# Performance work log

Measured on AMD Instinct MI355X. Metric: run time of the kernel, lower is better.

The kernel has to match this reference:

```python
import jax, jax.numpy as jnp
from jax import lax

D_MODEL = 1024
BATCH = 32
SEQ = 256
DEPTH = 4
DEC_BATCH = 4
DEC_SEQ = 4096
PAST_LEN = 256

GRID_W = 64
N_MIXERS = 3
D_INNER = D_MODEL
RMS_EPS = 1e-6
RWKV_HEAD = 64
RWKV_HEADS = D_INNER // RWKV_HEAD
DECAY_LORA = 64
ICL_LORA = 64
GN_EPS = 64e-5
HEAD_DIM = 64
N_HEADS = D_INNER // HEAD_DIM
KV_HEADS = 4
Q_PER_KV = N_HEADS // KV_HEADS
ROPE_FREQS = HEAD_DIM // 4
ROPE_BASE = 10000.0
Q_BLOCK = 128
ATTN_IN_COLS = (N_HEADS + 2 * KV_HEADS) * HEAD_DIM + D_INNER
CONV_W = 3
N_LAYERS_A = (DEPTH + 2) // 3
N_LAYERS_B = (DEPTH + 1) // 3
N_LAYERS_C = DEPTH // 3


def rmsnorm(x, w):
    x32 = x.astype(jnp.float32)
    y = x32 * lax.rsqrt(jnp.mean(x32 * x32, axis=-1, keepdims=True) + RMS_EPS)
    return (y * w.astype(jnp.float32)).astype(x.dtype)


def neighbours(x):
    z = jnp.zeros_like(x[:, :1])
    prev = jnp.concatenate([z, x[:, :-1]], axis=1)
    nxt = jnp.concatenate([x[:, 1:], z], axis=1)
    return prev, nxt


def axial_rope_tables(rows):
    row = jnp.repeat(jnp.arange(rows), GRID_W)
    col = jnp.tile(jnp.arange(GRID_W), rows)
    inv = ROPE_BASE ** (-jnp.arange(ROPE_FREQS, dtype=jnp.float32) / ROPE_FREQS)
    ang = jnp.stack([row, col], axis=-1).astype(jnp.float32)[:, :, None] * inv
    return jnp.cos(ang), jnp.sin(ang)


def rope2d(x, cos, sin):
    xa = x.astype(jnp.float32).reshape(x.shape[:-1] + (2, 2, ROPE_FREQS))
    x1, x2 = xa[..., 0, :], xa[..., 1, :]
    c, s = cos[:, None], sin[:, None]
    out = jnp.stack([x1 * c - x2 * s, x2 * c + x1 * s], axis=-2)
    return out.reshape(x.shape).astype(x.dtype)


def block_attention(q, k, v):
    b, s = q.shape[:2]
    nb = s // Q_BLOCK
    qb = q.reshape(b, nb, Q_BLOCK, KV_HEADS, Q_PER_KV, HEAD_DIM).swapaxes(0, 1)
    scale = HEAD_DIM ** -0.5

    def one_block(qi):
        sc = jnp.einsum('bqkgd,btkd->bkgqt', qi, k).astype(jnp.float32) * scale
        pr = jax.nn.softmax(sc, axis=-1).astype(v.dtype)
        return jnp.einsum('bkgqt,btkd->bqkgd', pr, v)

    o = lax.map(one_block, qb)
    return o.swapaxes(0, 1).reshape(b, s, N_HEADS * HEAD_DIM)


def bidir_delta_scan(r, w, k, v, kk, a, s0):
    def orient(t):
        return jnp.concatenate([t[:, :, :1], jnp.flip(t[:, :, 1:], axis=1)], axis=2)

    xs = tuple(jnp.moveaxis(orient(t), 1, 0) for t in (r, w, k, v, kk, a))

    def step(S, inp):
        r_t, w_t, k_t, v_t, kk_t, a_t = inp
        sa = jnp.einsum('bdhvk,bdhk->bdhv', S, -kk_t)
        S = (S * w_t[..., None, :] + sa[..., None] * (kk_t * a_t)[..., None, :]
             + v_t[..., None] * k_t[..., None, :])
        return S, jnp.einsum('bdhvk,bdhk->bdhv', S, r_t)

    s_final, ys = lax.scan(step, s0, xs)
    return orient(jnp.moveaxis(ys, 0, 1)), s_final


def rwkv_mixer(h, p, j, s0):
    b, s, _ = h.shape
    prev, nxt = neighbours(h)
    xx = 0.5 * (prev + nxt) - h
    xs = h[:, :, None, :] + xx[:, :, None, :] * p['rwkv_mu'][j]
    rkvg = jnp.einsum('bsmd,mde->bsme', xs[:, :, :4], p['rwkv_w_in'][j])
    r, k, v, g = rkvg[:, :, 0], rkvg[:, :, 1], rkvg[:, :, 2], rkvg[:, :, 3]
    xw, xa = xs[:, :, 4], xs[:, :, 5]
    lw = p['rwkv_decay0'][j] + jnp.einsum(
        'bszr,zre->bsze', jnp.tanh(jnp.einsum('bsd,zdr->bszr', xw, p['rwkv_decay1'][j])), p['rwkv_decay2'][j])
    decay = jnp.exp(-jnp.exp(-jax.nn.softplus(-lw.astype(jnp.float32)) - 0.5))
    icl = jax.nn.sigmoid((p['rwkv_icl0'][j] + jnp.einsum(
        'bszr,zre->bsze', jnp.einsum('bsd,zdr->bszr', xa, p['rwkv_icl1'][j]), p['rwkv_icl2'][j])).astype(jnp.float32))

    def heads(t):
        return t.reshape(t.shape[:-1] + (RWKV_HEADS, RWKV_HEAD)).astype(jnp.float32)

    kk = heads(k * p['rwkv_k_k'][j])
    kk = kk / jnp.maximum(jnp.sqrt(jnp.sum(kk * kk, axis=-1, keepdims=True)), 1e-12)
    k_dir = k[:, :, None].astype(jnp.float32) * (1.0 + (icl - 1.0) * p['rwkv_k_a'][j].astype(jnp.float32))
    r_h, v_h, k_h, w_h, a_h = heads(r), heads(v), heads(k_dir), heads(decay), heads(icl)

    def two(t):
        return jnp.broadcast_to(t[:, :, None], (b, s, 2) + t.shape[2:])

    y, s_final = bidir_delta_scan(two(r_h), w_h, k_h, two(v_h), two(kk), a_h, s0)
    y = y.sum(axis=2)
    mu = jnp.mean(y, axis=-1, keepdims=True)
    var = jnp.mean(jnp.square(y - mu), axis=-1, keepdims=True)
    y = ((y - mu) * lax.rsqrt(var + GN_EPS)).reshape(b, s, D_INNER)
    y = y * p['rwkv_gn_w'][j].astype(jnp.float32) + p['rwkv_gn_b'][j].astype(jnp.float32)
    bonus = (jnp.sum(r_h[:, :, None] * k_h * p['rwkv_r_k'][j].astype(jnp.float32), axis=-1, keepdims=True)
             * v_h[:, :, None]).sum(axis=2).reshape(b, s, D_INNER)
    out = ((y + bonus) * jax.nn.silu(g.astype(jnp.float32))).astype(h.dtype)
    return out @ p['rwkv_w_out'][j], s_final.astype(h.dtype)


def attn_qkvg(h, p, j):
    b, s, _ = h.shape
    nq, nk = N_HEADS * HEAD_DIM, KV_HEADS * HEAD_DIM
    proj = h @ p['attn_w_in'][j]
    q = rmsnorm(proj[..., :nq].reshape(b, s, N_HEADS, HEAD_DIM), p['attn_q_norm'][j])
    k = rmsnorm(proj[..., nq:nq + nk].reshape(b, s, KV_HEADS, HEAD_DIM), p['attn_k_norm'][j])
    v = proj[..., nq + nk:nq + 2 * nk].reshape(b, s, KV_HEADS, HEAD_DIM)
    g = proj[..., nq + 2 * nk:]
    return q, k, v, g


def attn_context(h, p, j):
    q, k, v, g = attn_qkvg(h, p, j)
    o = block_attention(q, k, v)
    return (o * jax.nn.silu(g)) @ p['attn_w_out'][j], (k, v)


def attn_latent(h, p, j, k_ctx, v_ctx, cos, sin):
    q, k, v, g = attn_qkvg(h, p, j)
    q, k = rope2d(q, cos, sin), rope2d(k, cos, sin)
    k_all = jnp.concatenate([k, k_ctx.astype(k.dtype)], axis=1)
    v_all = jnp.concatenate([v, v_ctx.astype(v.dtype)], axis=1)
    o = block_attention(q, k_all, v_all)
    return (o * jax.nn.silu(g)) @ p['attn_w_out'][j]


def conv_mixer(h, p, j):
    proj = h @ p['conv_w_in'][j]
    bg, cg, u, g = jnp.split(proj, 4, axis=-1)
    u = cg * u
    prev, nxt = neighbours(u)
    w = p['conv_w'][j]
    u = prev * w[0] + u * w[1] + nxt * w[2] + p['conv_b'][j]
    return (bg * u * jax.nn.silu(g)) @ p['conv_w_out'][j]


def sublayer(x, cond, p, i, mixer_fn):
    ada = jax.nn.silu(cond) @ p['w_ada'][i] + p['b_ada'][i]
    shift, scale, gate = jnp.split(ada[:, None, :], 3, axis=-1)
    h = rmsnorm(x, p['norm_pre'][i]) * (1.0 + scale) + shift
    m, extra = mixer_fn(h)
    return x + gate * rmsnorm(m, p['norm_post'][i]), extra


def setup_inputs(seed: int = 0) -> dict:
    key = jax.random.key(seed)
    ks = iter(jax.random.split(key, 64))
    D, E = D_MODEL, D_INNER

    def nrm(shape, scale):
        return jax.random.normal(next(ks), shape, jnp.float32) * scale

    def uni(shape):
        return jax.random.uniform(next(ks), shape, jnp.float32)

    return {
        'x_prompt': nrm((BATCH, SEQ, D), 1.0),
        'x_sample': nrm((DEC_BATCH, DEC_SEQ, D), 1.0),
        'state_rwkv': nrm((DEC_BATCH, N_LAYERS_A, 2, RWKV_HEADS, RWKV_HEAD, RWKV_HEAD), 0.3),
        'cache_k': nrm((DEC_BATCH, N_LAYERS_B, PAST_LEN, KV_HEADS, HEAD_DIM), 1.0),
        'cache_v': nrm((DEC_BATCH, N_LAYERS_B, PAST_LEN, KV_HEADS, HEAD_DIM), 1.0),
        'c': nrm((DEC_BATCH, D), 1.0),
        'c_ctx': nrm((D,), 1.0),
        'norm_pre': 1.0 + nrm((DEPTH, D), 0.02),
        'norm_post': 1.0 + nrm((DEPTH, D), 0.02),
        'w_ada': nrm((DEPTH, D, 3 * D), 0.5 * D ** -0.5),
        'b_ada': nrm((DEPTH, 3 * D), 0.02),
        'rwkv_mu': uni((N_LAYERS_A, 6, D)),
        'rwkv_w_in': nrm((N_LAYERS_A, 4, D, E), D ** -0.5),
        'rwkv_decay0': nrm((N_LAYERS_A, 2, E), 0.5),
        'rwkv_decay1': nrm((N_LAYERS_A, 2, D, DECAY_LORA), D ** -0.5),
        'rwkv_decay2': nrm((N_LAYERS_A, 2, DECAY_LORA, E), 0.3 * DECAY_LORA ** -0.5),
        'rwkv_icl0': nrm((N_LAYERS_A, 2, E), 0.5),
        'rwkv_icl1': nrm((N_LAYERS_A, 2, D, ICL_LORA), D ** -0.5),
        'rwkv_icl2': nrm((N_LAYERS_A, 2, ICL_LORA, E), 0.3 * ICL_LORA ** -0.5),
        'rwkv_k_k': 0.85 + nrm((N_LAYERS_A, E), 0.02),
        'rwkv_k_a': 1.0 + nrm((N_LAYERS_A, E), 0.02),
        'rwkv_r_k': nrm((N_LAYERS_A, RWKV_HEADS, RWKV_HEAD), 0.1),
        'rwkv_gn_w': 1.0 + nrm((N_LAYERS_A, E), 0.02),
        'rwkv_gn_b': nrm((N_LAYERS_A, E), 0.02),
        'rwkv_w_out': nrm((N_LAYERS_A, E, D), E ** -0.5),
        'attn_w_in': nrm((N_LAYERS_B, D, ATTN_IN_COLS), D ** -0.5),
        'attn_q_norm': 1.0 + nrm((N_LAYERS_B, HEAD_DIM), 0.02),
        'attn_k_norm': 1.0 + nrm((N_LAYERS_B, HEAD_DIM), 0.02),
        'attn_w_out': nrm((N_LAYERS_B, E, D), E ** -0.5),
        'conv_w_in': nrm((N_LAYERS_C, D, 4 * E), D ** -0.5),
        'conv_w': nrm((N_LAYERS_C, CONV_W, E), CONV_W ** -0.5),
        'conv_b': nrm((N_LAYERS_C, E), 0.02),
        'conv_w_out': nrm((N_LAYERS_C, E, D), E ** -0.5),
    }


def reference(x_prompt, x_sample, state_rwkv, cache_k, cache_v, c, c_ctx,
              norm_pre, norm_post, w_ada, b_ada,
              rwkv_mu, rwkv_w_in, rwkv_decay0, rwkv_decay1, rwkv_decay2,
              rwkv_icl0, rwkv_icl1, rwkv_icl2, rwkv_k_k, rwkv_k_a, rwkv_r_k,
              rwkv_gn_w, rwkv_gn_b, rwkv_w_out,
              attn_w_in, attn_q_norm, attn_k_norm, attn_w_out,
              conv_w_in, conv_w, conv_b, conv_w_out):
# ... rest of the reference not shown
```

## Files before the change

### kernel.hip

```cpp
#include <hip/hip_runtime.h>
#include <hip/hip_cooperative_groups.h>
#include <cstdio>
namespace cg = cooperative_groups;

typedef unsigned short bf16_t;
using bf16x8 = __attribute__((ext_vector_type(8))) short;
using f32x16 = __attribute__((ext_vector_type(16))) float;
using u32x4 = __attribute__((ext_vector_type(4))) unsigned;
using u32x2 = __attribute__((ext_vector_type(2))) unsigned;

#define NT 512
#ifndef REP_GEMM
#define REP_GEMM 1
#endif
#ifndef REP_SCAN
#define REP_SCAN 1
#endif
#ifndef REP_ATTN
#define REP_ATTN 1
#endif
#ifndef REP_SYNC
#define REP_SYNC 1
#endif
#define DI __device__ __forceinline__
#define MFMA32(a, b, c) __builtin_amdgcn_mfma_f32_32x32x16_bf16((a), (b), (c), 0, 0, 0)

struct P { const float* in[33]; float* out; unsigned char* ws; };

constexpr size_t WS_ADA = 0;
constexpr size_t WS_ROPE = 262144;
constexpr size_t WS_BON = 327680;
constexpr size_t WS_HID = WS_BON + 2097152;
constexpr size_t WS_W = WS_HID + 8388608;
constexpr size_t WS_SLOT = WS_W + 39845888;
constexpr size_t SLOT_ELEMS = (size_t)16384 * 1024;
constexpr int RW_IN0 = 0, RW_OUT0 = 4352, RW_STRIDE = 5376, AT_IN = 10752, AT_OUT = 13312, CV_IN = 14336, CV_OUT = 18432;
constexpr size_t OUT_YP = 0, OUT_YS = 8388608, OUT_ST = 25165824, OUT_CK = 33554432, OUT_CV = 35651584;
constexpr int LDS_BYTES = 135168 + 16;
constexpr size_t WS_BAR = 278528;

typedef __bf16 bf16x2_t __attribute__((ext_vector_type(2)));
typedef float f32x2_t __attribute__((ext_vector_type(2)));
DI unsigned pack2(float a, float b) { f32x2_t v = {a, b}; return __builtin_bit_cast(unsigned, __builtin_convertvector(v, bf16x2_t)); }
DI unsigned f2bf(float x) { return (unsigned)__builtin_bit_cast(unsigned short, (__bf16)x); }
DI float bflo(unsigned u) { return __uint_as_float(u << 16); }
DI float bfhi(unsigned u) { return __uint_as_float(u & 0xffff0000u); }
DI float bf1(bf16_t u) { return __uint_as_float(((unsigned)u) << 16); }

template <int CTRL> DI float dppf(float v) { return __int_as_float(__builtin_amdgcn_update_dpp(0, __float_as_int(v), CTRL, 0xF, 0xF, true)); }
DI float reduce16(float v) { v += dppf<0xB1>(v); v += dppf<0x4E>(v); v += dppf<0x141>(v); v += dppf<0x140>(v); return v; }
DI float wave_sum(float v) { v = reduce16(v); v += __shfl_xor(v, 16); v += __shfl_xor(v, 32); return v; }
DI float quad_sum(float v) { v += dppf<0xB1>(v); v += dppf<0x4E>(v); return v; }
DI float silu(float x) { return x / (1.f + __expf(-x)); }
DI int opq(int v) { asm volatile("" : "+s"(v)); return v; }
DI int otid() { int t = threadIdx.x; asm volatile("" : "+v"(t)); return t; }

DI void conv_tiles(const float* __restrict__ src, int N, bf16_t* __restrict__ dst, float* lds) {
  const int tid = otid();
  const int tilesN = N >> 6, ntiles = 16 * tilesN;
  for (int tile = blockIdx.x; tile < ntiles; tile += gridDim.x) {
    const int kt = tile / tilesN, nt = tile - kt * tilesN, k0 = kt * 64, n0 = nt * 64;
#pragma unroll
    for (int i = 0; i < 8; ++i) { const int k = (tid >> 6) + 8 * i, n = tid & 63; lds[k * 65 + n] = src[(size_t)(k0 + k) * N + n0 + n]; }
    __syncthreads();
    { const int n = tid >> 3, kc = (tid & 7) * 8; u32x4 o;
#pragma unroll
      for (int j = 0; j < 4; ++j) o[j] = pack2(lds[(kc + 2 * j) * 65 + n], lds[(kc + 2 * j + 1) * 65 + n]);
      *(u32x4*)(dst + (size_t)(n0 + n) * 1024 + k0 + kc) = o; }
    __syncthreads();
  }
}

DI void phase0(const P& p, unsigned char* ldsb) {
  float* lds = (float*)ldsb;
  const int tid = otid();
  bf16_t* W = (bf16_t*)(p.ws + WS_W);
#pragma unroll 1
  for (int e = 0; e < opq(22); ++e) {
    const float* src; int N, drow;
    if (e < 18) {
      const int j = e / 9, q = e - j * 9;
      if (q < 4) { src = p.in[12] + (size_t)(j * 4 + q) * 1048576; N = 1024; drow = RW_IN0 + j * RW_STRIDE + q * 1024; }
      else if (q < 6) { src = p.in[14] + (size_t)(j * 2 + q - 4) * 65536; N = 64; drow = RW_IN0 + j * RW_STRIDE + 4096 + (q - 4) * 64; }
      else if (q < 8) { src = p.in[17] + (size_t)(j * 2 + q - 6) * 65536; N = 64; drow = RW_IN0 + j * RW_STRIDE + 4224 + (q - 6) * 64; }
// ... 273 lines not shown
        bf16_t* vt = slots + 4 * SLOT_ELEMS + SLOT_ELEMS / 2 + ((size_t)(b * 4 + kvh) * 64) * Ltot + s;
#pragma unroll
        for (int d = 0; d < 64; ++d) { *vt = (bf16_t)f2bf(x[d]); vt += Ltot; asm volatile("" : "+v"(vt)); }
      } else {
        bf16_t* dg = slots + 3 * SLOT_ELEMS + (size_t)t * 1024 + (nt - 12) * 128 + hh * 64;
#pragma unroll
        for (int q = 0; q < 8; ++q) { u32x4 o; o[0] = pack2(x[8 * q], x[8 * q + 1]); o[1] = pack2(x[8 * q + 2], x[8 * q + 3]); o[2] = pack2(x[8 * q + 4], x[8 * q + 5]); o[3] = pack2(x[8 * q + 6], x[8 * q + 7]); *(u32x4*)(dg + 8 * q) = o; }
      }
    }
    __syncthreads();
  }
}

DI u32x4 cat8(const u32x2 lo, const u32x2 hi) { u32x4 v; v[0] = lo[0]; v[1] = lo[1]; v[2] = hi[0]; v[3] = hi[1]; return v; }
DI void phase_scan(const P& p, int g, int jl, unsigned char* lds) {
  const int tid = otid(), lane = tid & 63, wave = tid >> 6, r = lane & 31, h = lane >> 5;
  const int L = g ? 4096 : 256, B = g ? 4 : 32, nsc = L >> 5;
  float* sR = (float*)lds; float* sW = sR + 2048; float* sKD = sW + 2048; float* sKK = sKD + 2048; float* sKKA = sKK + 2048;
  bf16_t* sHW = (bf16_t*)(lds + 40960); bf16_t* sHA = (bf16_t*)(lds + 45568);
  bf16_t* oAL = (bf16_t*)(lds + 50176); bf16_t* oRH = (bf16_t*)(lds + 54784); bf16_t* oBE = (bf16_t*)(lds + 59392); bf16_t* oGA = (bf16_t*)(lds + 64000);
  bf16_t* oBEt = (bf16_t*)(lds + 68608); bf16_t* oGAt = (bf16_t*)(lds + 73728); bf16_t* oUt = (bf16_t*)(lds + 78848); bf16_t* oZt = (bf16_t*)(lds + 83968);
  float* Bm = (float*)(lds + 89088); float* RHS = (float*)(lds + 93696); float* lamC = (float*)(lds + 101888); float* sP = (float*)(lds + 102144);
  unsigned char* frag = lds + 104192;
  const bf16_t* slots = (const bf16_t*)(p.ws + WS_SLOT);
  const bf16_t* Rg = slots + 1 * SLOT_ELEMS; const bf16_t* Kg = slots + 2 * SLOT_ELEMS; const bf16_t* Vg = slots + 3 * SLOT_ELEMS;
  const bf16_t* hid = (const bf16_t*)(p.ws + WS_HID);
  float* bon = (float*)(p.ws + WS_BON);
  const int ntasks = B * 32;
  for (int task = blockIdx.x; task < ntasks; task += gridDim.x) {
    const int z = task & 1, head = (task >> 1) & 15, b = task >> 5;
    bf16_t* Yg = (bf16_t*)(p.ws + WS_SLOT) + (z ? 0 : 5) * SLOT_ELEMS;
    const int mat = (wave >> 1) & 1, ntt = wave & 1;
    unsigned char* lfr = lds + 110336 + (wave & 3) * 4096;
    if (wave < 4) {
      const float* W2 = (mat ? p.in[18] : p.in[15]) + (size_t)(jl * 2 + z) * 65536 + head * 64 + 32 * ntt + r;
#pragma unroll
      for (int kk = 0; kk < 4; ++kk) { u32x4 pk;
#pragma unroll
        for (int j = 0; j < 4; ++j) pk[j] = pack2(W2[(size_t)(16 * kk + 8 * h + 2 * j) * 1024], W2[(size_t)(16 * kk + 8 * h + 2 * j + 1) * 1024]);
        *(u32x4*)(lfr + (kk * 64 + lane) * 16) = pk; }
    }
    const float bias = (mat ? p.in[16] : p.in[13])[(jl * 2 + z) * 1024 + head * 64 + 32 * ntt + r];
    const float kkc = p.in[19][jl * 1024 + head * 64 + lane], kac = p.in[20][jl * 1024 + head * 64 + lane], rkc = p.in[21][jl * 1024 + head * 64 + lane];
    f32x16 st0, st1;
#pragma unroll
    for (int q = 0; q < 16; ++q) { st0[q] = 0.f; st1[q] = 0.f; }
    const size_t stbase = ((((size_t)(b * 2 + jl) * 2 + z) * 16 + head) * 64 + (32 * (wave & 1) + r)) * 64;
    if (g && wave < 2) {
#pragma unroll
      for (int gq = 0; gq < 4; ++gq) {
        const float4 s0 = *(const float4*)(p.in[2] + stbase + 8 * gq + 4 * h), s1 = *(const float4*)(p.in[2] + stbase + 32 + 8 * gq + 4 * h);
        st0[4 * gq] = s0.x; st0[4 * gq + 1] = s0.y; st0[4 * gq + 2] = s0.z; st0[4 * gq + 3] = s0.w;
        st1[4 * gq] = s1.x; st1[4 * gq + 1] = s1.y; st1[4 * gq + 2] = s1.z; st1[4 * gq + 3] = s1.w;
      }
    }
    u32x4 pre[3];
#define SCAN_LOAD(sc_)                                                                                    \
    _Pragma("unroll") for (int i = 0; i < 3; ++i) {                                                       \
      const int id = tid + 512 * i;                                                                       \
      if (id < 1280) {                                                                                    \
        const int arr = id >> 8, s = (id >> 3) & 31, cc = (id & 7) * 8;                                   \
        const int tl = z ? (L - 1 - ((sc_) * 32 + s)) : ((sc_) * 32 + s);                                 \
        const size_t tok = (size_t)b * L + tl;                                                            \
        if (arr < 3) pre[i] = *(const u32x4*)((arr == 0 ? Rg : (arr == 1 ? Kg : Vg)) + tok * 1024 + head * 64 + cc); \
        else pre[i] = *(const u32x4*)(hid + tok * 256 + (arr - 3) * 128 + z * 64 + cc);                   \
      }                                                                                                   \
    }
    SCAN_LOAD(0)
    for (int sc = 0; sc < nsc; ++sc) {
      {
      const int tid = otid(), lane = tid & 63, wave = tid >> 6, r = lane & 31, h = lane >> 5; (void)r; (void)h; (void)lane; (void)wave;
#pragma unroll
      for (int i = 0; i < 3; ++i) {
        const int id = tid + 512 * i;
        if (id < 1280) {
          const int arr = id >> 8, s = (id >> 3) & 31, cc = (id & 7) * 8;
          const u32x4 u = pre[i];
          if (arr < 2) { float* d = (arr == 0 ? sR : sKD) + s * 64 + cc;
            *(float4*)d = make_float4(bflo(u[0]), bfhi(u[0]), bflo(u[1]), bfhi(u[1])); *(float4*)(d + 4) = make_float4(bflo(u[2]), bfhi(u[2]), bflo(u[3]), bfhi(u[3])); }
          else if (arr == 2) {
#pragma unroll
            for (int j = 0; j < 4; ++j) { oUt[(cc + 2 * j) * 40 + s] = (bf16_t)(u[j] & 0xffffu); oUt[(cc + 2 * j + 1) * 40 + s] = (bf16_t)(u[j] >> 16); }
          } else *(u32x4*)((arr == 3 ? sHW : sHA) + s * 72 + cc) = u;
        }
      }
      }
      __syncthreads();
      if (sc + 1 < nsc) { SCAN_LOAD(sc + 1) }
      {
      const int tid = otid(), lane = tid & 63, wave = tid >> 6, r = lane & 31, h = lane >> 5; (void)r; (void)h; (void)lane; (void)wave;
      {
        f32x16 acc;
#pragma unroll
        for (int i = 0; i < 16; ++i) acc[i] = 0.f;
        const int mat = (wave >> 1) & 1, ntt = wave & 1, hi8 = wave >> 2;
        const bf16_t* sH = mat ? sHA : sHW;
#pragma unroll
        for (int kk = 0; kk < 4; ++kk) { const bf16x8 a = *(const bf16x8*)(sH + r * 72 + 16 * kk + 8 * h); const bf16x8 bw = *(const bf16x8*)(lfr + (kk * 64 + lane) * 16); acc = MFMA32(a, bw, acc); }
#pragma unroll
        for (int i = 0; i < 16; ++i) {
          if ((i >> 3) != hi8) continue;
          const int srow = (i & 3) + 8 * (i >> 2) + 4 * h, c = 32 * ntt + r;
          const float xv = acc[i] + bias;
          const float sg = __builtin_amdgcn_rcpf(1.f + __expf(-xv));
          if (mat == 0) sW[srow * 64 + c] = __expf(-0.60653065971263342f * sg);
          else sKKA[srow * 64 + c] = sg;
        }
      }
      }
      __syncthreads();
      {
      const int tid = otid(), lane = tid & 63, wave = tid >> 6, r = lane & 31, h = lane >> 5; (void)r; (void)h; (void)lane; (void)wave;
#pragma unroll
      for (int i = 0; i < 4; ++i) {
        const int s = wave + 8 * i; const int c = lane;
        const float kraw = sKD[s * 64 + c], a = sKKA[s * 64 + c], rr = sR[s * 64 + c];
        const float pk = kraw * kkc; const float ss = wave_sum(pk * pk);
        const float kk = pk * rsqrtf(fmaxf(ss, 1e-24f));
        const float kd = kraw * (1.f + (a - 1.f) * kac);
        const float bs = wave_sum(rr * kd * rkc);
        sKD[s * 64 + c] = kd; sKK[s * 64 + c] = kk; sKKA[s * 64 + c] = kk * a;
        if (c == 0) { const int tl = z ? (L - 1 - (sc * 32 + s)) : (sc * 32 + s); bon[(((size_t)b * L + tl) * 16 + head) * 2 + z] = bs; }
      }
      }
      __syncthreads();
      {
        const int k = lane, tq = wave;
        float wq[4];
#pragma unroll
        for (int j = 0; j < 4; ++j) wq[j] = sW[(4 * tq + j) * 64 + k];
        sP[tq * 64 + k] = (wq[0] * wq[1]) * (wq[2] * wq[3]);
        __syncthreads();
        float lam = 1.f;
#pragma unroll
        for (int q = 0; q < 7; ++q) { const float pq = sP[q * 64 + k]; lam *= (q < tq) ? pq : 1.f; }
        u32x2 bt, gt; float nb[4], gg[4];
#pragma unroll
        for (int j = 0; j < 4; ++j) {
          const int t = 4 * tq + j;
          const float lamp = lam; lam = lamp * wq[j];
          const float inv = __builtin_amdgcn_rcpf(lam);
          const float al = lamp * sKK[t * 64 + k], be = sKKA[t * 64 + k] * inv, ga = sKD[t * 64 + k] * inv, rh = lam * sR[t * 64 + k];
          oAL[t * 72 + k] = (bf16_t)f2bf(al); oRH[t * 72 + k] = (bf16_t)f2bf(rh); oBE[t * 72 + k] = (bf16_t)f2bf(be); oGA[t * 72 + k] = (bf16_t)f2bf(ga);
          nb[j] = -be; gg[j] = ga;
        }
        bt[0] = pack2(nb[0], nb[1]); bt[1] = pack2(nb[2], nb[3]); gt[0] = pack2(gg[0], gg[1]); gt[1] = pack2(gg[2], gg[3]);
        *(u32x2*)(oBEt + k * 40 + 4 * tq) = bt; *(u32x2*)(oGAt + k * 40 + 4 * tq) = gt;
        if (tq == 7) lamC[k] = lam;
      }
      __syncthreads();
      {
      const int tid = otid(), lane = tid & 63, wave = tid >> 6, r = lane & 31, h = lane >> 5; (void)r; (void)h; (void)lane; (void)wave;
      if (wave < 4) {
        const bf16_t* As = (wave & 1) ? oGA : oBE; const bf16_t* Bs = (wave < 2) ? oAL : oRH;
        f32x16 x;
#pragma unroll
        for (int q = 0; q < 16; ++q) x[q] = 0.f;
#pragma unroll
        for (int s = 0; s < 4; ++s) { const bf16x8 a = *(const bf16x8*)(As + r * 72 + 16 * s + 8 * h); const bf16x8 bb = *(const bf16x8*)(Bs + r * 72 + 16 * s + 8 * h); x = MFMA32(a, bb, x); }
#pragma unroll
        for (int q = 0; q < 16; ++q) { const int i = (q & 3) + 8 * (q >> 2) + 4 * h; const bool keep = (wave < 2) ? (i < r) : (i <= r); x[q] = keep ? x[q] : 0.f; }
        if (wave == 0) {
#pragma unroll
          for (int gq = 0; gq < 4; ++gq) *(float4*)(Bm + r * 36 + 8 * gq + 4 * h) = make_float4(x[4 * gq], x[4 * gq + 1], x[4 * gq + 2], x[4 * gq + 3]);
        } else {
          const float sg = (wave == 2) ? -1.f : 1.f;
#pragma unroll
          for (int s = 0; s < 2; ++s) { u32x4 pk;
#pragma unroll
            for (int j = 0; j < 4; ++j) pk[j] = pack2(sg * x[8 * s + 2 * j], sg * x[8 * s + 2 * j + 1]);
            *(u32x4*)(frag + (((wave - 1) * 2 + s) * 64 + lane) * 16) = pk; }
        }
      }
      }
      __syncthreads();
      f32x16 y0;
#pragma unroll
      for (int q = 0; q < 16; ++q) y0[q] = 0.f;
      const int vloc = 32 * (wave & 1) + r;
      if (wave < 2) {
        f32x16 a0;
#pragma unroll
        for (int q = 0; q < 16; ++q) a0[q] = 0.f;
#pragma unroll
        for (int kb = 0; kb < 2; ++kb)
#pragma unroll
          for (int s = 0; s < 2; ++s) {
            u32x4 pk;
#pragma unroll
            for (int j = 0; j < 4; ++j) pk[j] = kb ? pack2(st1[8 * s + 2 * j], st1[8 * s + 2 * j + 1]) : pack2(st0[8 * s + 2 * j], st0[8 * s + 2 * j + 1]);
            const bf16x8 sf = __builtin_bit_cast(bf16x8, pk);
            const int ko = 32 * kb + 16 * s + 4 * h;
            const u32x4 aa = cat8(*(const u32x2*)(oAL + r * 72 + ko), *(const u32x2*)(oAL + r * 72 + ko + 8));
            const u32x4 ar = cat8(*(const u32x2*)(oRH + r * 72 + ko), *(const u32x2*)(oRH + r * 72 + ko + 8));
            a0 = MFMA32(__builtin_bit_cast(bf16x8, aa), sf, a0);
            y0 = MFMA32(__builtin_bit_cast(bf16x8, ar), sf, y0);
          }
#pragma unroll
        for (int s = 0; s < 2; ++s) {
          const bf16x8 fg = *(const bf16x8*)(frag + ((0 * 2 + s) * 64 + lane) * 16);
          const bf16x8 fpg = *(const bf16x8*)(frag + ((2 * 2 + s) * 64 + lane) * 16);
          const u32x4 ub = cat8(*(const u32x2*)(oUt + vloc * 40 + 16 * s + 4 * h), *(const u32x2*)(oUt + vloc * 40 + 16 * s + 4 * h + 8));
          a0 = MFMA32(fg, __builtin_bit_cast(bf16x8, ub), a0);
          y0 = MFMA32(fpg, __builtin_bit_cast(bf16x8, ub), y0);
        }
#pragma unroll
        for (int q = 0; q < 16; ++q) RHS[((q & 3) + 8 * (q >> 2) + 4 * h) * 64 + vloc] = a0[q];
        float* park = sR + wave * 3072 + lane * 4;
#pragma unroll
        for (int gq = 0; gq < 4; ++gq) {
          *(float4*)(park + gq * 256) = make_float4(st0[4 * gq], st0[4 * gq + 1], st0[4 * gq + 2], st0[4 * gq + 3]);
          *(float4*)(park + 1024 + gq * 256) = make_float4(st1[4 * gq], st1[4 * gq + 1], st1[4 * gq + 2], st1[4 * gq + 3]);
          *(float4*)(park + 2048 + gq * 256) = make_float4(y0[4 * gq], y0[4 * gq + 1], y0[4 * gq + 2], y0[4 * gq + 3]);
        }
      }
      __syncthreads();
      {
      const int tid = otid(), lane = tid & 63, wave = tid >> 6, r = lane & 31, h = lane >> 5; (void)r; (void)h; (void)lane; (void)wave;
      if (wave < 2) {
        float zv[32];
        const __attribute__((address_space(3))) float* Bmo = (const __attribute__((address_space(3))) float*)Bm;
        const __attribute__((address_space(3))) float* RHo = (const __attribute__((address_space(3))) float*)(RHS + vloc);
        asm volatile("" : "+v"(Bmo), "+v"(RHo));
#pragma unroll
        for (int t = 0; t < 32; ++t) zv[t] = 0.f;
        float4 cb[8], nb8[8]; float crhs = RHo[0], nrhs = 0.f;
#pragma unroll
        for (int q = 0; q < 8; ++q) { cb[q] = make_float4(0.f, 0.f, 0.f, 0.f); nb8[q] = make_float4(0.f, 0.f, 0.f, 0.f); }
#pragma unroll
        for (int t = 0; t < 32; ++t) {
          if (t + 1 < 32) {
            nrhs = RHo[(t + 1) * 64];
#pragma unroll
            for (int i4 = 0; i4 < (t + 4) / 4; ++i4) { typedef float f4v __attribute__((ext_vector_type(4))); const f4v q4 = *(const __attribute__((address_space(3))) f4v*)(Bmo + (t + 1) * 36 + 4 * i4); nb8[i4] = make_float4(q4[0], q4[1], q4[2], q4[3]); }
          }
          float a0s = crhs, a1s = 0.f, a2s = 0.f, a3s = 0.f;
#pragma unroll
          for (int i4 = 0; i4 < (t + 3) / 4; ++i4) {
            a0s -= cb[i4].x * zv[4 * i4]; a1s -= cb[i4].y * zv[4 * i4 + 1]; a2s -= cb[i4].z * zv[4 * i4 + 2]; a3s -= cb[i4].w * zv[4 * i4 + 3];
          }
          zv[t] = (a0s + a1s) + (a2s + a3s);
          asm volatile("" : "+v"(zv[t]) :: "memory");
          crhs = nrhs;
#pragma unroll
          for (int i4 = 0; i4 < 8; ++i4) cb[i4] = nb8[i4];
        }
        if (h == 0) {
#pragma unroll
          for (int q = 0; q < 4; ++q) { u32x4 o;
#pragma unroll
            for (int j = 0; j < 4; ++j) o[j] = pack2(zv[8 * q + 2 * j], zv[8 * q + 2 * j + 1]);
            *(u32x4*)(oZt + vloc * 40 + 8 * q) = o; }
        }
      }
      }
      __syncthreads();
      {
      const int tid = otid(), lane = tid & 63, wave = tid >> 6, r = lane & 31, h = lane >> 5; (void)r; (void)h; (void)lane; (void)wave;
      if (wave < 2) {
        { const float* park = sR + wave * 3072 + lane * 4;
#pragma unroll
          for (int gq = 0; gq < 4; ++gq) {
            const float4 a = *(const float4*)(park + gq * 256), bq = *(const float4*)(park + 1024 + gq * 256), cq = *(const float4*)(park + 2048 + gq * 256);
            st0[4 * gq] = a.x; st0[4 * gq + 1] = a.y; st0[4 * gq + 2] = a.z; st0[4 * gq + 3] = a.w;
            st1[4 * gq] = bq.x; st1[4 * gq + 1] = bq.y; st1[4 * gq + 2] = bq.z; st1[4 * gq + 3] = bq.w;
            y0[4 * gq] = cq.x; y0[4 * gq + 1] = cq.y; y0[4 * gq + 2] = cq.z; y0[4 * gq + 3] = cq.w;
          } }
#pragma unroll
        for (int s = 0; s < 2; ++s) {
          const bf16x8 ub = *(const bf16x8*)(oUt + vloc * 40 + 16 * s + 8 * h), zb = *(const bf16x8*)(oZt + vloc * 40 + 16 * s + 8 * h);
          const bf16x8 g0 = *(const bf16x8*)(oGAt + r * 40 + 16 * s + 8 * h), g1 = *(const bf16x8*)(oGAt + (32 + r) * 40 + 16 * s + 8 * h);
          const bf16x8 b0 = *(const bf16x8*)(oBEt + r * 40 + 16 * s + 8 * h), b1 = *(const bf16x8*)(oBEt + (32 + r) * 40 + 16 * s + 8 * h);
          st0 = MFMA32(g0, ub, st0); st0 = MFMA32(b0, zb, st0);
          st1 = MFMA32(g1, ub, st1); st1 = MFMA32(b1, zb, st1);
          const bf16x8 fpb = *(const bf16x8*)(frag + ((1 * 2 + s) * 64 + lane) * 16);
          const u32x4 z8 = cat8(*(const u32x2*)(oZt + vloc * 40 + 16 * s + 4 * h), *(const u32x2*)(oZt + vloc * 40 + 16 * s + 4 * h + 8));
          y0 = MFMA32(fpb, __builtin_bit_cast(bf16x8, z8), y0);
        }
#pragma unroll
        for (int gq = 0; gq < 4; ++gq) {
          const float4 l0 = *(const float4*)(lamC + 8 * gq + 4 * h), l1 = *(const float4*)(lamC + 32 + 8 * gq + 4 * h);
          st0[4 * gq] *= l0.x; st0[4 * gq + 1] *= l0.y; st0[4 * gq + 2] *= l0.z; st0[4 * gq + 3] *= l0.w;
          st1[4 * gq] *= l1.x; st1[4 * gq + 1] *= l1.y; st1[4 * gq + 2] *= l1.z; st1[4 * gq + 3] *= l1.w;
        }
#pragma unroll
        for (int q = 0; q < 16; ++q) {
          const int t = (q & 3) + 8 * (q >> 2) + 4 * h; const int tl = z ? (L - 1 - (sc * 32 + t)) : (sc * 32 + t);
          Yg[((size_t)b * L + tl) * 1024 + head * 64 + vloc] = (bf16_t)f2bf(y0[q]);
        }
      }
      }
      __syncthreads();
    }
#undef SCAN_LOAD
    if (g == 0 && wave < 2) {
#pragma unroll
      for (int gq = 0; gq < 4; ++gq) {
        *(float4*)(p.out + OUT_ST + stbase + 8 * gq + 4 * h) = make_float4(st0[4 * gq], st0[4 * gq + 1], st0[4 * gq + 2], st0[4 * gq + 3]);
        *(float4*)(p.out + OUT_ST + stbase + 32 + 8 * gq + 4 * h) = make_float4(st1[4 * gq], st1[4 * gq + 1], st1[4 * gq + 2], st1[4 * gq + 3]);
      }
    }
    __syncthreads();
  }
}

DI void phase_rwkv_combine(const P& p, int g, int jl) {
  const int T = g ? 16384 : 8192;
  const int tid = otid(); const int lane = tid & 63, wave = tid >> 6;
  bf16_t* slots = (bf16_t*)(p.ws + WS_SLOT);
  const float* bon = (const float*)(p.ws + WS_BON);
  for (int t = blockIdx.x * 8 + wave; t < T; t += gridDim.x * 8) {
    const size_t o = (size_t)t * 1024 + 16 * lane; const int head = lane >> 2;
    float y[16], v[16], gg[16];
#pragma unroll
    for (int q = 0; q < 2; ++q) {
      const u32x4 a = *(const u32x4*)(slots + 5 * SLOT_ELEMS + o + 8 * q), bq = *(const u32x4*)(slots + 0 * SLOT_ELEMS + o + 8 * q);
      const u32x4 vq = *(const u32x4*)(slots + 3 * SLOT_ELEMS + o + 8 * q), gq = *(const u32x4*)(slots + 4 * SLOT_ELEMS + o + 8 * q);
#pragma unroll
      for (int i = 0; i < 4; ++i) { y[8 * q + 2 * i] = bflo(a[i]) + bflo(bq[i]); y[8 * q + 2 * i + 1] = bfhi(a[i]) + bfhi(bq[i]);
        v[8 * q + 2 * i] = bflo(vq[i]); v[8 * q + 2 * i + 1] = bfhi(vq[i]); gg[8 * q + 2 * i] = bflo(gq[i]); gg[8 * q + 2 * i + 1] = bfhi(gq[i]); }
    }
    float s = 0.f;
#pragma unroll
    for (int i = 0; i < 16; ++i) s += y[i];
    const float mean = quad_sum(s) * (1.f / 64.f);
    float vs = 0.f;
// ... 160 lines not shown
DI void xcd_barrier(const XcdBarrier& b) {
  asm volatile("s_waitcnt vmcnt(0)" ::: "memory");
  __syncthreads();
  if (threadIdx.x == 0) {
    unsigned* bar = b.bar;
    __builtin_amdgcn_s_waitcnt(0);
    unsigned nloc = b.st[0], nx = b.st[1];
    if (nloc == 0u) { xcd_barrier_complete(bar, b.x, nloc, nx); b.st[0] = nloc; b.st[1] = nx; }
    const unsigned old = xb_add(&bar[XB_XSUB(b.x)], 1u);
    const unsigned gen = old / nloc;
    if (old + 1u == (gen + 1u) * nloc) {
      __builtin_amdgcn_fence(__ATOMIC_RELEASE, "agent");
      asm volatile("s_waitcnt vmcnt(0)" ::: "memory");
      const unsigned og = xb_add(&bar[XB_TOP], 1u);
      const unsigned tg = og / nx;
      if (og + 1u == (tg + 1u) * nx) xb_add(&bar[XB_TOPGEN], 1u);
      else XB_SPIN(xb_ld(&bar[XB_TOPGEN]) == tg, bar);
      __builtin_amdgcn_fence(__ATOMIC_ACQUIRE, "agent");
      xb_add(&bar[XB_XGEN(b.x)], 1u);
      asm volatile("s_waitcnt vmcnt(0)" ::: "memory");
    } else {
      XB_SPIN(xb_ld(&bar[XB_XGEN(b.x)]) == gen, bar);
      __builtin_amdgcn_fence(__ATOMIC_ACQUIRE, "agent");
      asm volatile("s_waitcnt vmcnt(0)" ::: "memory");
    }
  }
  __syncthreads();
}

#define GPTR(T, x) ((T*)(__attribute__((address_space(1))) T*)(x))
__global__ void __launch_bounds__(NT) mega(P p) {
  extern __shared__ __attribute__((aligned(16))) unsigned char lds[];
  cg::grid_group grid = cg::this_grid();
  volatile LAS unsigned* st = (volatile LAS unsigned*)(lds + 135168);
  if (threadIdx.x < 4) st[threadIdx.x] = 0u;
  __syncthreads();
  const XcdBarrier xbar = xcd_barrier_post((unsigned*)(p.ws + WS_BAR), st);
  phase0(p, lds);
  grid.sync();
  const P& p0 = p;
  for (int step = 0; step < 50; ++step) {
    const int g = step / 25, rem = step - g * 25, layer = rem / 5, sub = rem - layer * 5;
    const int kind = layer % 3, jl = layer / 3;
    const int T = g ? 16384 : 8192, Lmask = g ? 4095 : 255;
    int op = -1;
    if (layer == 4) op = (sub == 0) ? 0 : -1;
    else if (sub == 0) op = 0;
    else if (kind == 0) op = sub == 1 ? 1 : (sub == 2 ? 2 : (sub == 3 ? 3 : 4));
    else if (kind == 1) op = sub == 1 ? 5 : (sub == 2 ? 6 : (sub == 3 ? 4 : -1));
    else op = sub == 1 ? 4 : (sub == 2 ? 7 : (sub == 3 ? 4 : -1));
    if (op < 0) continue;
    P p = p0;
    { size_t zo_ = 0; asm volatile("" : "+s"(zo_)); p.ws = p0.ws + zo_; p.out = p0.out + zo_; }
    bf16_t* slots = (bf16_t*)(p.ws + WS_SLOT);
    const bf16_t* W = (const bf16_t*)(p.ws + WS_W);
    if (op == 0) {
      const float* xin = p.in[g]; float* xout = p.out + (g ? OUT_YS : OUT_YP);
      phase_norm(p, g, layer - 1, layer < 4 ? layer : -1, layer <= 1 ? xin : xout, xout, slots + SLOT_ELEMS, slots);
      if (kind == 1 && g == 1 && layer < 4) phase_cache_copy(p);
    } else if (op == 1) {
      for (int rep = 0; rep < opq(REP_GEMM); ++rep) phase_gemm<1, 0>(p, g, slots, W + (size_t)(RW_IN0 + jl * RW_STRIDE) * 1024, T, 4352, p.in[11] + jl * 6144, Lmask, slots + SLOT_ELEMS, 1, lds);
    } else if (op == 2) {
      for (int rep = 0; rep < opq(REP_SCAN); ++rep) phase_scan(p, g, jl, lds);
    } else if (op == 3) {
      phase_rwkv_combine(p, g, jl);
    } else if (op == 4) {
      const bf16_t* A; const bf16_t* Bt; int N; bf16_t* dst;
// ... 41 lines not shown
```

Before: 5.184 ms.

## Overlap RWKV chunk preprocessing with the triangular solve using warp specialization

Restructures the RWKV scan loop into a software pipeline. Waves 4-7 load and preprocess chunk sc+1 (decay and ICL LoRA MFMA, key normalisation, bonus) while waves 0-1 run the serial 32-row triangular solve for chunk sc, which is split across the existing barriers. The U tile is double-buffered and the state park area moves to new LDS, so LDS use grows. wave_sum also switches its final cross-row reduction from shuffles to readlanes. The aim is to hide the preprocessing latency behind the serial solve, at the cost of more LDS and fewer waves doing the preprocessing.

```diff
diff --git a/kernel.hip b/kernel.hip
--- a/kernel.hip
+++ b/kernel.hip
@@ -36,7 +36,7 @@
 constexpr size_t SLOT_ELEMS = (size_t)16384 * 1024;
 constexpr int RW_IN0 = 0, RW_OUT0 = 4352, RW_STRIDE = 5376, AT_IN = 10752, AT_OUT = 13312, CV_IN = 14336, CV_OUT = 18432;
 constexpr size_t OUT_YP = 0, OUT_YS = 8388608, OUT_ST = 25165824, OUT_CK = 33554432, OUT_CV = 35651584;
-constexpr int LDS_BYTES = 135168 + 16;
+constexpr int LDS_BYTES = 156416 + 16;
 constexpr size_t WS_BAR = 278528;
 
 typedef __bf16 bf16x2_t __attribute__((ext_vector_type(2)));
@@ -49,7 +49,8 @@
 
 template <int CTRL> DI float dppf(float v) { return __int_as_float(__builtin_amdgcn_update_dpp(0, __float_as_int(v), CTRL, 0xF, 0xF, true)); }
 DI float reduce16(float v) { v += dppf<0xB1>(v); v += dppf<0x4E>(v); v += dppf<0x141>(v); v += dppf<0x140>(v); return v; }
-DI float wave_sum(float v) { v = reduce16(v); v += __shfl_xor(v, 16); v += __shfl_xor(v, 32); return v; }
+DI float rdl(float v, int l) { return __int_as_float(__builtin_amdgcn_readlane(__float_as_int(v), l)); }
+DI float wave_sum(float v) { v = reduce16(v); return (rdl(v, 0) + rdl(v, 16)) + (rdl(v, 32) + rdl(v, 48)); }
 DI float quad_sum(float v) { v += dppf<0xB1>(v); v += dppf<0x4E>(v); return v; }
 DI float silu(float x) { return x / (1.f + __expf(-x)); }
 DI int opq(int v) { asm volatile("" : "+s"(v)); return v; }
@@ -389,7 +390,7 @@
     bf16_t* Yg = (bf16_t*)(p.ws + WS_SLOT) + (z ? 0 : 5) * SLOT_ELEMS;
     const int mat = (wave >> 1) & 1, ntt = wave & 1;
     unsigned char* lfr = lds + 110336 + (wave & 3) * 4096;
-    if (wave < 4) {
+    if (wave >= 4) {
       const float* W2 = (mat ? p.in[18] : p.in[15]) + (size_t)(jl * 2 + z) * 65536 + head * 64 + 32 * ntt + r;
 #pragma unroll
       for (int kk = 0; kk < 4; ++kk) { u32x4 pk;
@@ -411,76 +412,41 @@
         st1[4 * gq] = s1.x; st1[4 * gq + 1] = s1.y; st1[4 * gq + 2] = s1.z; st1[4 * gq + 3] = s1.w;
       }
     }
-    u32x4 pre[3];
+    u32x4 pre[5];
+    const int ht = tid - 256;
 #define SCAN_LOAD(sc_)                                                                                    \
-    _Pragma("unroll") for (int i = 0; i < 3; ++i) {                                                       \
-      const int id = tid + 512 * i;                                                                       \
-      if (id < 1280) {                                                                                    \
-        const int arr = id >> 8, s = (id >> 3) & 31, cc = (id & 7) * 8;                                   \
-        const int tl = z ? (L - 1 - ((sc_) * 32 + s)) : ((sc_) * 32 + s);                                 \
-        const size_t tok = (size_t)b * L + tl;                                                            \
-        if (arr < 3) pre[i] = *(const u32x4*)((arr == 0 ? Rg : (arr == 1 ? Kg : Vg)) + tok * 1024 + head * 64 + cc); \
-        else pre[i] = *(const u32x4*)(hid + tok * 256 + (arr - 3) * 128 + z * 64 + cc);                   \
+    { const int ht2 = otid() - 256;                                                                       \
+    _Pragma("unroll") for (int i = 0; i < 5; ++i) {                                                       \
+      const int id = ht2 + 256 * i;                                                                       \
+      const int arr = id >> 8, s = (id >> 3) & 31, cc = (id & 7) * 8;                                     \
+      const int tl = z ? (L - 1 - ((sc_) * 32 + s)) : ((sc_) * 32 + s);                                   \
+      const size_t tok = (size_t)b * L + tl;                                                              \
+      if (arr < 3) pre[i] = *(const u32x4*)((arr == 0 ? Rg : (arr == 1 ? Kg : Vg)) + tok * 1024 + head * 64 + cc); \
+      else pre[i] = *(const u32x4*)(hid + tok * 256 + (arr - 3) * 128 + z * 64 + cc);                     \
+    } }
+#define SOLVE_ROWS(T0, T1)                                                                                \
+    _Pragma("unroll") for (int t = (T0); t < (T1); ++t) {                                                 \
+      if (t + 1 < 32) {                                                                                   \
+        nrhs = RHo[(t + 1) * 64];                                                                         \
+        _Pragma("unroll") for (int i4 = 0; i4 < (t + 4) / 4; ++i4) { const f4v q4 = *(const __attribute__((address_space(3))) f4v*)(Bmo + (t + 1) * 36 + 4 * i4); nb8[i4] = make_float4(q4[0], q4[1], q4[2], q4[3]); } \
       }                                                                                                   \
-    }
-    SCAN_LOAD(0)
-    for (int sc = 0; sc < nsc; ++sc) {
-      {
-      const int tid = otid(), lane = tid & 63, wave = tid >> 6, r = lane & 31, h = lane >> 5; (void)r; (void)h; (void)lane; (void)wave;
-#pragma unroll
-      for (int i = 0; i < 3; ++i) {
-        const int id = tid + 512 * i;
-        if (id < 1280) {
-          const int arr = id >> 8, s = (id >> 3) & 31, cc = (id & 7) * 8;
-          const u32x4 u = pre[i];
-          if (arr < 2) { float* d = (arr == 0 ? sR : sKD) + s * 64 + cc;
-            *(float4*)d = make_float4(bflo(u[0]), bfhi(u[0]), bflo(u[1]), bfhi(u[1])); *(float4*)(d + 4) = make_float4(bflo(u[2]), bfhi(u[2]), bflo(u[3]), bfhi(u[3])); }
-          else if (arr == 2) {
-#pragma unroll
-            for (int j = 0; j < 4; ++j) { oUt[(cc + 2 * j) * 40 + s] = (bf16_t)(u[j] & 0xffffu); oUt[(cc + 2 * j + 1) * 40 + s] = (bf16_t)(u[j] >> 16); }
-          } else *(u32x4*)((arr == 3 ? sHW : sHA) + s * 72 + cc) = u;
-        }
-      }
-      }
-      __syncthreads();
-      if (sc + 1 < nsc) { SCAN_LOAD(sc + 1) }
-      {
-      const int tid = otid(), lane = tid & 63, wave = tid >> 6, r = lane & 31, h = lane >> 5; (void)r; (void)h; (void)lane; (void)wave;
-      {
-        f32x16 acc;
-#pragma unroll
-        for (int i = 0; i < 16; ++i) acc[i] = 0.f;
-        const int mat = (wave >> 1) & 1, ntt = wave & 1, hi8 = wave >> 2;
-        const bf16_t* sH = mat ? sHA : sHW;
-#pragma unroll
-        for (int kk = 0; kk < 4; ++kk) { const bf16x8 a = *(const bf16x8*)(sH + r * 72 + 16 * kk + 8 * h); const bf16x8 bw = *(const bf16x8*)(lfr + (kk * 64 + lane) * 16); acc = MFMA32(a, bw, acc); }
-#pragma unroll
-        for (int i = 0; i < 16; ++i) {
-          if ((i >> 3) != hi8) continue;
-          const int srow = (i & 3) + 8 * (i >> 2) + 4 * h, c = 32 * ntt + r;
-          const float xv = acc[i] + bias;
-          const float sg = __builtin_amdgcn_rcpf(1.f + __expf(-xv));
-          if (mat == 0) sW[srow * 64 + c] = __expf(-0.60653065971263342f * sg);
-          else sKKA[srow * 64 + c] = sg;
-        }
-      }
-      }
-      __syncthreads();
-      {
-      const int tid = otid(), lane = tid & 63, wave = tid >> 6, r = lane & 31, h = lane >> 5; (void)r; (void)h; (void)lane; (void)wave;
-#pragma unroll
-      for (int i = 0; i < 4; ++i) {
-        const int s = wave + 8 * i; const int c = lane;
-        const float kraw = sKD[s * 64 + c], a = sKKA[s * 64 + c], rr = sR[s * 64 + c];
-        const float pk = kraw * kkc; const float ss = wave_sum(pk * pk);
-        const float kk = pk * rsqrtf(fmaxf(ss, 1e-24f));
-        const float kd = kraw * (1.f + (a - 1.f) * kac);
-        const float bs = wave_sum(rr * kd * rkc);
-        sKD[s * 64 + c] = kd; sKK[s * 64 + c] = kk; sKKA[s * 64 + c] = kk * a;
-        if (c == 0) { const int tl = z ? (L - 1 - (sc * 32 + s)) : (sc * 32 + s); bon[(((size_t)b * L + tl) * 16 + head) * 2 + z] = bs; }
-      }
-      }
-      __syncthreads();
+      float a0s = crhs, a1s = 0.f, a2s = 0.f, a3s = 0.f;                                                  \
+      _Pragma("unroll") for (int i4 = 0; i4 < (t + 3) / 4; ++i4) {                                        \
+        a0s -= cb[i4].x * zv[4 * i4]; a1s -= cb[i4].y * zv[4 * i4 + 1]; a2s -= cb[i4].z * zv[4 * i4 + 2]; a3s -= cb[i4].w * zv[4 * i4 + 3]; } \
+      zv[t] = (a0s + a1s) + (a2s + a3s);                                                                  \
+      asm volatile("" : "+v"(zv[t]) :: "memory");                                                         \
+      crhs = nrhs;                                                                                        \
+      _Pragma("unroll") for (int i4 = 0; i4 < 8; ++i4) cb[i4] = nb8[i4];                                  \
+    }
+    typedef float f4v __attribute__((ext_vector_type(4)));
+    if (wave >= 4) { SCAN_LOAD(0) }
+    for (int sc = -1; sc < nsc; ++sc) {
+      const bool st_on = sc >= 0, hl_on = sc + 1 < nsc;
+      bf16_t* oUc = (bf16_t*)(lds + ((sc & 1) ? 126720 : 78848));
+      bf16_t* oUn = (bf16_t*)(lds + ((sc & 1) ? 78848 : 126720));
+      f32x16 y0;
+      const int vloc = 32 * (wave & 1) + r;
+      if (st_on) {
       {
         const int k = lane, tq = wave;
         float wq[4];
@@ -531,14 +497,10 @@
       }
       }
       __syncthreads();
-      f32x16 y0;
-#pragma unroll
-      for (int q = 0; q < 16; ++q) y0[q] = 0.f;
-      const int vloc = 32 * (wave & 1) + r;
       if (wave < 2) {
         f32x16 a0;
 #pragma unroll
-        for (int q = 0; q < 16; ++q) a0[q] = 0.f;
+        for (int q = 0; q < 16; ++q) { a0[q] = 0.f; y0[q] = 0.f; }
 #pragma unroll
         for (int kb = 0; kb < 2; ++kb)
 #pragma unroll
@@ -557,13 +519,13 @@
         for (int s = 0; s < 2; ++s) {
           const bf16x8 fg = *(const bf16x8*)(frag + ((0 * 2 + s) * 64 + lane) * 16);
           const bf16x8 fpg = *(const bf16x8*)(frag + ((2 * 2 + s) * 64 + lane) * 16);
-          const u32x4 ub = cat8(*(const u32x2*)(oUt + vloc * 40 + 16 * s + 4 * h), *(const u32x2*)(oUt + vloc * 40 + 16 * s + 4 * h + 8));
+          const u32x4 ub = cat8(*(const u32x2*)(oUc + vloc * 40 + 16 * s + 4 * h), *(const u32x2*)(oUc + vloc * 40 + 16 * s + 4 * h + 8));
           a0 = MFMA32(fg, __builtin_bit_cast(bf16x8, ub), a0);
           y0 = MFMA32(fpg, __builtin_bit_cast(bf16x8, ub), y0);
         }
 #pragma unroll
         for (int q = 0; q < 16; ++q) RHS[((q & 3) + 8 * (q >> 2) + 4 * h) * 64 + vloc] = a0[q];
-        float* park = sR + wave * 3072 + lane * 4;
+        float* park = (float*)(lds + 131840) + wave * 3072 + lane * 4;
 #pragma unroll
         for (int gq = 0; gq < 4; ++gq) {
           *(float4*)(park + gq * 256) = make_float4(st0[4 * gq], st0[4 * gq + 1], st0[4 * gq + 2], st0[4 * gq + 3]);
@@ -571,51 +533,78 @@
           *(float4*)(park + 2048 + gq * 256) = make_float4(y0[4 * gq], y0[4 * gq + 1], y0[4 * gq + 2], y0[4 * gq + 3]);
         }
       }
-      __syncthreads();
+      }
+      float zv[32]; float4 cb[8], nb8[8]; float crhs = 0.f, nrhs = 0.f;
+#pragma unroll
+      for (int t = 0; t < 32; ++t) zv[t] = 0.f;
+#pragma unroll
+      for (int q = 0; q < 8; ++q) { cb[q] = make_float4(0.f, 0.f, 0.f, 0.f); nb8[q] = make_float4(0.f, 0.f, 0.f, 0.f); }
+      const __attribute__((address_space(3))) float* Bmo = (const __attribute__((address_space(3))) float*)(unsigned)(unsigned long long)Bm;
+      const __attribute__((address_space(3))) float* RHo = (const __attribute__((address_space(3))) float*)(unsigned)(unsigned long long)(RHS + vloc);
+      asm volatile("" : "+v"(Bmo), "+v"(RHo));
+      if (wave < 2 && st_on) crhs = RHo[0];
+      if (wave < 2) { if (st_on) { SOLVE_ROWS(0, 10) } }
+      else if (wave >= 4 && hl_on) {
+#pragma unroll
+        for (int i = 0; i < 5; ++i) {
+          const int id = ht + 256 * i; const int arr = id >> 8, s = (id >> 3) & 31, cc = (id & 7) * 8;
+          const u32x4 u = pre[i];
+          if (arr < 2) { float* d = (arr == 0 ? sR : sKD) + s * 64 + cc;
+            *(float4*)d = make_float4(bflo(u[0]), bfhi(u[0]), bflo(u[1]), bfhi(u[1])); *(float4*)(d + 4) = make_float4(bflo(u[2]), bfhi(u[2]), bflo(u[3]), bfhi(u[3])); }
+          else if (arr == 2) {
+#pragma unroll
+            for (int j = 0; j < 4; ++j) { oUn[(cc + 2 * j) * 40 + s] = (bf16_t)(u[j] & 0xffffu); oUn[(cc + 2 * j + 1) * 40 + s] = (bf16_t)(u[j] >> 16); }
+          } else *(u32x4*)((arr == 3 ? sHW : sHA) + s * 72 + cc) = u;
+        }
+        if (sc + 2 < nsc) { SCAN_LOAD(sc + 2) }
+      }
+      __syncthreads();
+      if (wave < 2) { if (st_on) { SOLVE_ROWS(10, 21) } }
+      else if (wave >= 4 && hl_on) {
+        f32x16 acc;
+#pragma unroll
+        for (int i = 0; i < 16; ++i) acc[i] = 0.f;
+        const bf16_t* sH = mat ? sHA : sHW;
+#pragma unroll
+        for (int kk = 0; kk < 4; ++kk) { const bf16x8 a = *(const bf16x8*)(sH + r * 72 + 16 * kk + 8 * h); const bf16x8 bw = *(const bf16x8*)(lfr + (kk * 64 + lane) * 16); acc = MFMA32(a, bw, acc); }
+#pragma unroll
+        for (int i = 0; i < 16; ++i) {
+          const int srow = (i & 3) + 8 * (i >> 2) + 4 * h, c = 32 * ntt + r;
+          const float xv = acc[i] + bias;
+          const float sg = __builtin_amdgcn_rcpf(1.f + __expf(-xv));
+          if (mat == 0) sW[srow * 64 + c] = __expf(-0.60653065971263342f * sg);
+          else sKKA[srow * 64 + c] = sg;
+        }
+      }
+      __syncthreads();
+      if (wave < 2) { if (st_on) {
+        SOLVE_ROWS(21, 32)
+        if (h == 0) {
+#pragma unroll
+          for (int q = 0; q < 4; ++q) { u32x4 o;
+#pragma unroll
+            for (int j = 0; j < 4; ++j) o[j] = pack2(zv[8 * q + 2 * j], zv[8 * q + 2 * j + 1]);
+            *(u32x4*)(oZt + vloc * 40 + 8 * q) = o; }
+        } } }
+      else if (wave >= 4 && hl_on) {
+#pragma unroll
+        for (int i = 0; i < 8; ++i) {
+          const int s = (wave - 4) + 4 * i; const int c = lane;
+          const float kraw = sKD[s * 64 + c], a = sKKA[s * 64 + c], rr = sR[s * 64 + c];
+          const float pk = kraw * kkc; const float ss = wave_sum(pk * pk);
+          const float kk = pk * rsqrtf(fmaxf(ss, 1e-24f));
+          const float kd = kraw * (1.f + (a - 1.f) * kac);
+          const float bs = wave_sum(rr * kd * rkc);
+          sKD[s * 64 + c] = kd; sKK[s * 64 + c] = kk; sKKA[s * 64 + c] = kk * a;
+          if (c == 0) { const int tl = z ? (L - 1 - ((sc + 1) * 32 + s)) : ((sc + 1) * 32 + s); bon[(((size_t)b * L + tl) * 16 + head) * 2 + z] = bs; }
+        }
+      }
+      __syncthreads();
+      if (st_on) {
       {
       const int tid = otid(), lane = tid & 63, wave = tid >> 6, r = lane & 31, h = lane >> 5; (void)r; (void)h; (void)lane; (void)wave;
       if (wave < 2) {
-        float zv[32];
-        const __attribute__((address_space(3))) float* Bmo = (const __attribute__((address_space(3))) float*)Bm;
-        const __attribute__((address_space(3))) float* RHo = (const __attribute__((address_space(3))) float*)(RHS + vloc);
-        asm volatile("" : "+v"(Bmo), "+v"(RHo));
-#pragma unroll
-        for (int t = 0; t < 32; ++t) zv[t] = 0.f;
-        float4 cb[8], nb8[8]; float crhs = RHo[0], nrhs = 0.f;
-#pragma unroll
-        for (int q = 0; q < 8; ++q) { cb[q] = make_float4(0.f, 0.f, 0.f, 0.f); nb8[q] = make_float4(0.f, 0.f, 0.f, 0.f); }
-#pragma unroll
-        for (int t = 0; t < 32; ++t) {
-          if (t + 1 < 32) {
-            nrhs = RHo[(t + 1) * 64];
-#pragma unroll
-            for (int i4 = 0; i4 < (t + 4) / 4; ++i4) { typedef float f4v __attribute__((ext_vector_type(4))); const f4v q4 = *(const __attribute__((address_space(3))) f4v*)(Bmo + (t + 1) * 36 + 4 * i4); nb8[i4] = make_float4(q4[0], q4[1], q4[2], q4[3]); }
-          }
-          float a0s = crhs, a1s = 0.f, a2s = 0.f, a3s = 0.f;
-#pragma unroll
-          for (int i4 = 0; i4 < (t + 3) / 4; ++i4) {
-            a0s -= cb[i4].x * zv[4 * i4]; a1s -= cb[i4].y * zv[4 * i4 + 1]; a2s -= cb[i4].z * zv[4 * i4 + 2]; a3s -= cb[i4].w * zv[4 * i4 + 3];
-          }
-          zv[t] = (a0s + a1s) + (a2s + a3s);
-          asm volatile("" : "+v"(zv[t]) :: "memory");
-          crhs = nrhs;
-#pragma unroll
-          for (int i4 = 0; i4 < 8; ++i4) cb[i4] = nb8[i4];
-        }
-        if (h == 0) {
-#pragma unroll
-          for (int q = 0; q < 4; ++q) { u32x4 o;
-#pragma unroll
-            for (int j = 0; j < 4; ++j) o[j] = pack2(zv[8 * q + 2 * j], zv[8 * q + 2 * j + 1]);
-            *(u32x4*)(oZt + vloc * 40 + 8 * q) = o; }
-        }
-      }
-      }
-      __syncthreads();
-      {
-      const int tid = otid(), lane = tid & 63, wave = tid >> 6, r = lane & 31, h = lane >> 5; (void)r; (void)h; (void)lane; (void)wave;
-      if (wave < 2) {
-        { const float* park = sR + wave * 3072 + lane * 4;
+        { const float* park = (const float*)(lds + 131840) + wave * 3072 + lane * 4;
 #pragma unroll
           for (int gq = 0; gq < 4; ++gq) {
             const float4 a = *(const float4*)(park + gq * 256), bq = *(const float4*)(park + 1024 + gq * 256), cq = *(const float4*)(park + 2048 + gq * 256);
@@ -625,7 +614,7 @@
           } }
 #pragma unroll
         for (int s = 0; s < 2; ++s) {
-          const bf16x8 ub = *(const bf16x8*)(oUt + vloc * 40 + 16 * s + 8 * h), zb = *(const bf16x8*)(oZt + vloc * 40 + 16 * s + 8 * h);
+          const bf16x8 ub = *(const bf16x8*)(oUc + vloc * 40 + 16 * s + 8 * h), zb = *(const bf16x8*)(oZt + vloc * 40 + 16 * s + 8 * h);
           const bf16x8 g0 = *(const bf16x8*)(oGAt + r * 40 + 16 * s + 8 * h), g1 = *(const bf16x8*)(oGAt + (32 + r) * 40 + 16 * s + 8 * h);
           const bf16x8 b0 = *(const bf16x8*)(oBEt + r * 40 + 16 * s + 8 * h), b1 = *(const bf16x8*)(oBEt + (32 + r) * 40 + 16 * s + 8 * h);
           st0 = MFMA32(g0, ub, st0); st0 = MFMA32(b0, zb, st0);
@@ -648,7 +637,9 @@
       }
       }
       __syncthreads();
-    }
+      }
+    }
+#undef SOLVE_ROWS
 #undef SCAN_LOAD
     if (g == 0 && wave < 2) {
 #pragma unroll
@@ -875,7 +866,7 @@
 __global__ void __launch_bounds__(NT) mega(P p) {
   extern __shared__ __attribute__((aligned(16))) unsigned char lds[];
   cg::grid_group grid = cg::this_grid();
-  volatile LAS unsigned* st = (volatile LAS unsigned*)(lds + 135168);
+  volatile LAS unsigned* st = (volatile LAS unsigned*)(lds + LDS_BYTES - 16);
   if (threadIdx.x < 4) st[threadIdx.x] = 0u;
   __syncthreads();
   const XcdBarrier xbar = xcd_barrier_post((unsigned*)(p.ws + WS_BAR), st);
```

After: 5.068 ms. 2.2% less time.
